# Performance work log

Hardware: AMD Instinct MI355X
Metric: run time of the kernel (lower is better)

Reference implementation:

```python
import math
import jax
import jax.numpy as jnp
from jax import lax

D_MODEL = 1024
BATCH = 2
SEQ = 16384
DEPTH = 2

GRID_W = 64
CTX_LEN = 256
HEAD_DIM = 64
N_BRANCH = 4
BRANCH_W = D_MODEL // N_BRANCH
BLOCK = 128
WINDOW = 128
ROPE_THETA = 10000.0
EPS = 1e-6
D_FF = 2816
N_SUB = 3
POOL_WINDOWS = (2, 4, 8, 16)
POOL_GROUP = BRANCH_W // len(POOL_WINDOWS)
WIN_HEADS = BRANCH_W // HEAD_DIM
WIN_KV_HEADS = WIN_HEADS // 2
GLB_HEADS = BRANCH_W // HEAD_DIM
GLB_KV_HEADS = GLB_HEADS // 2
SSM_GROUP = 16
SSM_GROUPS = BRANCH_W // SSM_GROUP
SSM_STATE = 64

O_KB = 0
O_VB = O_KB + WIN_KV_HEADS * HEAD_DIM
O_UC = O_VB + WIN_KV_HEADS * HEAD_DIM
O_KD = O_UC + BRANCH_W
O_VD = O_KD + GLB_KV_HEADS * HEAD_DIM
CTX_COLS = O_VD + GLB_KV_HEADS * HEAD_DIM
O_QB = CTX_COLS
O_QD = O_QB + WIN_HEADS * HEAD_DIM
O_XA = O_QD + GLB_HEADS * HEAD_DIM
O_GATE = O_XA + BRANCH_W
IN_W = O_GATE + N_BRANCH * D_MODEL


def rms_norm(x, g):
    x32 = x.astype(jnp.float32)
    y = x32 * lax.rsqrt(jnp.mean(x32 * x32, axis=-1, keepdims=True) + EPS)
    return (y * g.astype(jnp.float32)).astype(x.dtype)


def modulate(h, shift, scale):
    return h * (1.0 + scale) + shift


def swiglu(h, w_in, w_out):
    gate, up = jnp.split(h @ w_in, 2, axis=-1)
    return (jax.nn.silu(gate) * up) @ w_out


def split_heads(z, n_heads):
    return z.reshape(z.shape[:-1] + (n_heads, HEAD_DIM))


def rope_tables(rows):
    n_freq = HEAD_DIM // 4
    row = jnp.repeat(jnp.arange(rows), GRID_W)
    col = jnp.tile(jnp.arange(GRID_W), rows)
    inv = ROPE_THETA ** (-jnp.arange(n_freq, dtype=jnp.float32) / n_freq)
    ang = jnp.stack([row, col], axis=-1).astype(jnp.float32)[..., None] * inv
    return jnp.cos(ang), jnp.sin(ang)


def apply_rope(x, cos, sin):
    xs = x.astype(jnp.float32).reshape(x.shape[:-1] + (2, 2, HEAD_DIM // 4))
    x1, x2 = xs[..., 0, :], xs[..., 1, :]
    c = cos[None, :, None]
    s = sin[None, :, None]
    out = jnp.stack([x1 * c - x2 * s, x2 * c + x1 * s], axis=-2)
    return out.reshape(x.shape).astype(x.dtype)


def multi_scale_pool(xa, w_pool, pool_scale):
    b, n, _ = xa.shape
    xg = xa.astype(jnp.float32).reshape(b, n, len(POOL_WINDOWS), POOL_GROUP)
    csum = jnp.concatenate([jnp.zeros((b, 1, len(POOL_WINDOWS), POOL_GROUP), jnp.float32),
                            jnp.cumsum(xg, axis=1)], axis=1)
    t = jnp.arange(n)
    pooled = []
    for gi, w in enumerate(POOL_WINDOWS):
        lo = jnp.clip(t - w // 2, 0, n)
        hi = jnp.clip(t - w // 2 + w, 0, n)
        cg = csum[:, :, gi]
        pooled.append((cg[:, hi] - cg[:, lo]) / (hi - lo).astype(jnp.float32)[:, None])
    diff = jnp.stack(pooled, axis=2) - xg
    y = jnp.einsum('bngc,gcd->bngd', diff, w_pool.astype(jnp.float32))
    return (y.reshape(b, n, BRANCH_W) * pool_scale.astype(jnp.float32)).astype(xa.dtype)


def window_attention(q, k, v, kc, vc, sink):
    b, n, h, dh = q.shape
    kvh = k.shape[2]
    g = h // kvh
    nb = n // BLOCK
    n_ctx = kc.shape[1]
    qb = q.reshape(b, nb, BLOCK, kvh, g, dh)
    pad = ((0, 0), (BLOCK, BLOCK), (0, 0), (0, 0))

    def band(z):
        zp = jnp.pad(z, pad).reshape(b, nb + 2, BLOCK, kvh, dh)
        return jnp.concatenate([zp[:, :-2], zp[:, 1:-1], zp[:, 2:]], axis=2)

    kw, vw = band(k), band(v)
    scale = dh ** -0.5
    s_lat = jnp.einsum('bnqhgd,bnkhd->bnhgqk', qb, kw, preferred_element_type=jnp.float32) * scale
    rel = (jnp.arange(3 * BLOCK)[None, :] - BLOCK) - jnp.arange(BLOCK)[:, None]
    kpos = jnp.arange(nb)[:, None] * BLOCK - BLOCK + jnp.arange(3 * BLOCK)[None, :]
    mask = (jnp.abs(rel) <= WINDOW)[None] & ((kpos >= 0) & (kpos < n))[:, None, :]
    s_lat = jnp.where(mask[None, :, None, None], s_lat, -jnp.inf)
    s_ctx = jnp.einsum('bnqhgd,bchd->bnhgqc', qb, kc, preferred_element_type=jnp.float32) * scale
    sink_col = jnp.broadcast_to(sink.astype(jnp.float32).reshape(1, 1, kvh, g, 1, 1), s_lat.shape[:-1] + (1,))
    p = jax.nn.softmax(jnp.concatenate([s_lat, s_ctx, sink_col], axis=-1), axis=-1)
    p_lat = p[..., :3 * BLOCK].astype(v.dtype)
    p_ctx = p[..., 3 * BLOCK:3 * BLOCK + n_ctx].astype(v.dtype)
    o = (jnp.einsum('bnhgqk,bnkhd->bnqhgd', p_lat, vw)
         + jnp.einsum('bnhgqc,bchd->bnqhgd', p_ctx, vc))
    return o.reshape(b, n, h * dh)


def context_attention(q, k, v, sink):
    b, c, h, dh = q.shape
    kvh = k.shape[2]
    g = h // kvh
    s = jnp.einsum('bqhgd,bkhd->bhgqk', q.reshape(b, c, kvh, g, dh), k,
                   preferred_element_type=jnp.float32) * dh ** -0.5
    if sink is not None:
        sink_col = jnp.broadcast_to(sink.astype(jnp.float32).reshape(1, kvh, g, 1, 1), s.shape[:-1] + (1,))
        s = jnp.concatenate([s, sink_col], axis=-1)
    p = jax.nn.softmax(s, axis=-1)[..., :k.shape[1]]
    o = jnp.einsum('bhgqk,bkhd->bqhgd', p.astype(v.dtype), v)
    return o.reshape(b, c, h * dh)


def global_attention(q, k_all, v_all):
    b, n, h, dh = q.shape
    kvh = k_all.shape[2]
    g = h // kvh
    nb = n // BLOCK
    qb = jnp.moveaxis(q.reshape(b, nb, BLOCK, kvh, g, dh), 1, 0)
    scale = dh ** -0.5

    def one_block(qblk):
        s = jnp.einsum('bqhgd,bkhd->bhgqk', qblk, k_all, preferred_element_type=jnp.float32) * scale
        p = jax.nn.softmax(s, axis=-1)
        return jnp.einsum('bhgqk,bkhd->bqhgd', p.astype(v_all.dtype), v_all)

    o = lax.map(one_block, qb)
    return jnp.moveaxis(o, 0, 1).reshape(b, n, h * dh)


def s5_discretize(a_re, a_im, log_dt, b_re, b_im):
    lam = lax.complex(a_re.astype(jnp.float32), a_im.astype(jnp.float32))
    dt = jnp.exp(log_dt.astype(jnp.float32))[:, None]
    lam_bar = jnp.exp(lam * dt)
    b_mat = lax.complex(b_re.astype(jnp.float32), b_im.astype(jnp.float32))
    return lam_bar, ((lam_bar - 1.0) / lam)[..., None] * b_mat


def _ssm_combine(e_i, e_j):
    a_i, b_i = e_i
    a_j, b_j = e_j
    return a_j * a_i, a_j * b_i + b_j


def s5_scan(u, lam_bar, b_bar, h0):
    bu = jnp.einsum('btgh,gph->btgp', u.astype(jnp.complex64), b_bar)
    bu = bu.at[:, 0].add(lam_bar * h0)
    a = jnp.broadcast_to(lam_bar, bu.shape)
    _, states = lax.associative_scan(_ssm_combine, (a, bu), axis=1)
    return states


def s5_readout(states, c_re, c_im):
    return (jnp.einsum('btgp,ghp->btgh', states.real, c_re.astype(jnp.float32))
            - jnp.einsum('btgp,ghp->btgh', states.imag, c_im.astype(jnp.float32)))


def s5_output(y, u, d_skip, w_glu):
    b, n = y.shape[:2]
    y = (y + d_skip.astype(jnp.float32).reshape(SSM_GROUPS, SSM_GROUP) * u).reshape(b, n, BRANCH_W)
    z = jax.nn.gelu(y) @ w_glu.astype(jnp.float32)
    return z[..., :BRANCH_W] * jax.nn.sigmoid(z[..., BRANCH_W:])


def maybe_flip(z, rev):
    return jnp.flip(z, axis=1) if rev else z


def s5_branch(u_lat, u_ctx, a_re, a_im, log_dt, b_re, b_im, c_re, c_im, d_skip, w_glu, with_ctx_out):
    b, n, _ = u_lat.shape
    ul = u_lat.astype(jnp.float32).reshape(b, n, SSM_GROUPS, SSM_GROUP)
    uc = u_ctx.astype(jnp.float32).reshape(b, u_ctx.shape[1], SSM_GROUPS, SSM_GROUP)
    h_zero = jnp.zeros((b, SSM_GROUPS, SSM_STATE), jnp.complex64)
    ys_lat, ys_ctx = [], []
    for d in range(2):
        rev = d == 1
        lam_bar, b_bar = s5_discretize(a_re[d], a_im[d], log_dt[d], b_re[d], b_im[d])
        st_ctx = s5_scan(maybe_flip(uc, rev), lam_bar, b_bar, h_zero)
        st_lat = s5_scan(maybe_flip(ul, rev), lam_bar, b_bar, st_ctx[:, -1])
        ys_lat.append(maybe_flip(s5_readout(st_lat, c_re[d], c_im[d]), rev))
        if with_ctx_out:
            ys_ctx.append(maybe_flip(s5_readout(st_ctx, c_re[d], c_im[d]), rev))
    y_lat = s5_output(ys_lat[0] + ys_lat[1], ul, d_skip, w_glu).astype(u_lat.dtype)
    if not with_ctx_out:
        return y_lat, None
    y_ctx = s5_output(ys_ctx[0] + ys_ctx[1], uc, d_skip, w_glu).astype(u_ctx.dtype)
    return y_lat, y_ctx


def merge_branches(branches, gate_logits, w_branch, w_out):
    g = jax.nn.sigmoid(gate_logits.reshape(gate_logits.shape[:-1] + (N_BRANCH, D_MODEL)))
    terms = [g[..., k, :] * (y_k @ w_branch[k]) for k, y_k in enumerate(branches)]
    return sum(terms[1:], terms[0]) @ w_out


def token_mixer(h, hc, cos, sin, w_in, sink, qk_g, pool_w, pool_scale, a_re, a_im, log_dt,
                b_re, b_im, c_re, c_im, d_skip, w_glu, w_branch, w_out, with_ctx_out):
    p = h @ w_in
    pc = hc @ (w_in if with_ctx_out else w_in[:, :CTX_COLS])
    q_g, k_g = qk_g[0], qk_g[1]
    k_win_c = split_heads(pc[..., O_KB:O_VB], WIN_KV_HEADS)
    v_win_c = split_heads(pc[..., O_VB:O_UC], WIN_KV_HEADS)
    k_glb_c = rms_norm(split_heads(pc[..., O_KD:O_VD], GLB_KV_HEADS), k_g)
    v_glb_c = split_heads(pc[..., O_VD:CTX_COLS], GLB_KV_HEADS)
    y_a = multi_scale_pool(p[..., O_XA:O_GATE], pool_w, pool_scale)
    q_win = apply_rope(split_heads(p[..., O_QB:O_QD], WIN_HEADS), cos, sin)
    k_win = apply_rope(split_heads(p[..., O_KB:O_VB], WIN_KV_HEADS), cos, sin)
    v_win = split_heads(p[..., O_VB:O_UC], WIN_KV_HEADS)
    y_b = window_attention(q_win, k_win, v_win, k_win_c, v_win_c, sink)
    y_c, y_c_ctx = s5_branch(p[..., O_UC:O_KD], pc[..., O_UC:O_KD], a_re, a_im, log_dt,
                             b_re, b_im, c_re, c_im, d_skip, w_glu, with_ctx_out)
    q_glb = apply_rope(rms_norm(split_heads(p[..., O_QD:O_XA], GLB_HEADS), q_g), cos, sin)
    k_glb = apply_rope(rms_norm(split_heads(p[..., O_KD:O_VD], GLB_KV_HEADS), k_g), cos, sin)
    v_glb = split_heads(p[..., O_VD:CTX_COLS], GLB_KV_HEADS)
    y_d = global_attention(q_glb, jnp.concatenate([k_glb_c, k_glb], axis=1),
                           jnp.concatenate([v_glb_c, v_glb], axis=1))
    y = merge_branches((y_a, y_b, y_c, y_d), p[..., O_GATE:], w_branch, w_out)
    if not with_ctx_out:
# ... rest of the reference not shown
```

## Files before the change

kernel.hip:

```cpp
#include <hip/hip_cooperative_groups.h>
#include <hip/hip_runtime.h>
#include <cstdio>
#include <cstdint>
namespace pg8 {
#define PG8_LAS __attribute__((address_space(3)))
typedef unsigned short bf16_t;
typedef short bf16x8 __attribute__((ext_vector_type(8)));
typedef float f32x4 __attribute__((ext_vector_type(4)));
typedef unsigned u32x4 __attribute__((ext_vector_type(4)));
constexpr int BM = 256, BK = 64, HALF = 128, HTB = HALF * BK * 2  , STAGE_BYTES = 8 * HTB, NXCD = 8, WGM = 8;

__host__ __device__ __forceinline__ int lds_byte(int r, int c) { const int st = (r >> 4) * 2 + (c >> 5), rr = r & 15, cc = c & 31, ob = rr * 64 + cc * 2; return st * 1024 + (ob ^ (((ob >> 9) & 1) << 5)); }
__host__ __device__ __forceinline__ void stage_rc(int b, int& R, int& C) { const int st = b / 1024, sb = b % 1024, swz = sb ^ (((sb >> 9) & 1) << 5); R = (st >> 1) * 16 + swz / 64; C = (st & 1) * 32 + (swz % 64) / 2; }
__host__ __device__ __forceinline__ int perm32(int rho) { const int n = rho >> 4, i = rho & 15; return 8 * (i >> 2) + 4 * n + (i & 3); }

struct Unit { int pm, pn, k0; };
struct Gemm { const bf16_t* A; const bf16_t* Bt; int M, N, K, ld; };

struct StaticOrder {
    int nM, nN, nwg, G, c;
    __host__ __device__ void init(int M, int N, int G_, int c_) { nM = M / BM; nN = N / BM; nwg = nM * nN; G = G_; c = c_; }
    __host__ __device__ bool next(int i, Unit& u) const {
        const long L = (long)i * G + c; if (L >= nwg) return false;
        int wgid = (int)L; { const int q = nwg / NXCD, r = nwg % NXCD, xcd = wgid % NXCD, off = wgid / NXCD; wgid = (xcd < r ? xcd * (q + 1) : r * (q + 1) + (xcd - r) * q) + off; }
// ... 345 lines not shown
  #undef KROW
  #undef DMA_V
  #undef CMASK
  #undef START
  #undef RESC
  #undef ROT
}
constexpr int ATTN_LDS_BYTES=LDS_BYTES;
#undef SBAR
#undef WAIT_BAR
}
constexpr int NWAVES = 8;
constexpr int DM = 1024, NBATCH = 2, SEQ = 16384, CTXL = 256, TOK = SEQ + CTXL  , MR = NBATCH * TOK  ;
constexpr int DFF = 2816, NSUBMOD = 9216, DEPTH = 2;
constexpr float EPS = 1e-6f, LOG2E = 1.4426950408889634f;
constexpr int S5L = 32, S5ROWS = 1280  , S5CH = MR / S5L  , S5K = 768;

typedef unsigned short bf16;
typedef unsigned v4u __attribute__((ext_vector_type(4)));
typedef float f32x4 __attribute__((ext_vector_type(4)));
#define LAS __attribute__((address_space(3)))
#define LDS_WAIT() asm volatile("s_waitcnt lgkmcnt(0)" ::: "memory")
__device__ __forceinline__ unsigned f2bf(float f) { unsigned u = __builtin_bit_cast(unsigned, f); return (u + 0x7fffu + ((u >> 16) & 1u)) >> 16; }
__device__ __forceinline__ unsigned pk2(float lo, float hi) { return f2bf(lo) | (f2bf(hi) << 16); }
__device__ __forceinline__ float bf2f(unsigned short h) { return __builtin_bit_cast(float, (unsigned)h << 16); }
__device__ __forceinline__ float sigm(float x) { return __builtin_amdgcn_rcpf(1.0f + __builtin_amdgcn_exp2f(-x * LOG2E)); }

constexpr size_t MiB = 1u << 20;
constexpr size_t WS_MOD = 1 * MiB, WS_XC = 2 * MiB;
constexpr size_t WS_W1T = 4 * MiB, WS_W2T = 26 * MiB, WS_WINT = 37 * MiB, WS_WBT = 48 * MiB, WS_WOT = 50 * MiB, WS_WGT = 52 * MiB, WS_WPT = 52 * MiB + 256 * 1024;
constexpr size_t WS_BTY = 53 * MiB, WS_BTE = 65 * MiB, WS_E = 71 * MiB, WS_A2 = 91 * MiB, WS_HN = 121 * MiB, WS_T = 186 * MiB;
constexpr size_t WS_R = 251 * MiB;
constexpr size_t WS_HID = WS_R, WS_GS = WS_R, WS_Q = WS_R + 65 * MiB, WS_K = WS_Q + 65 * MiB / 2, WS_V = WS_K + 65 * MiB / 4, WS_XA = WS_V + 65 * MiB / 4, WS_G = WS_XA + 65 * MiB / 4,
                 WS_DIFF = WS_G + 65 * MiB / 4, WS_Y4 = WS_DIFF + 65 * MiB / 4, WS_END = WS_Y4 + 65 * MiB;
static_assert(WS_END <= 512 * MiB && WS_HID + (size_t)MR * DFF * 2 <= WS_Y4 + 65 * MiB, "ws map");
constexpr int RING_BYTES = 131072, LDS_BYTES = 147456;

struct Args { const float* in[26]; float* out; unsigned char* ws; int ph_lo, ph_hi; };
struct Frame { LAS unsigned char* lds; int lane, wave, vcu, G; };
typedef const volatile __attribute__((address_space(4))) unsigned long long karg_t;
__device__ __forceinline__ unsigned long long karg(int i) { return ((karg_t*)__builtin_amdgcn_kernarg_segment_ptr())[i]; }
#define AIN(i) ((const float*)karg(i))
#define AOUT ((float*)karg(26))
#define AWS ((unsigned char*)karg(27))
#define WSP(T, off) ((T*)(AWS + (off)))

__device__ __forceinline__ float* xrow_ptr(float* lat, float* ctxp, int r) { const int b = r / TOK, i = r - b * TOK; return i < CTXL ? ctxp + (size_t)(b * CTXL + i) * DM : lat + (size_t)(b * SEQ + i - CTXL) * DM; }

using pg8::f32x4; using pg8::Unit; using pg8::bf16_t; using pg8::cvt_pk_bf16; using pg8::u32x4;
#define EPI_ARGS const pg8::f32x4 (&acc)[2][2][4][2], const pg8::Unit& u, int wr, int wc, int fr_, int fq_
#define EPI_PIN int fr = fr_, fq = fq_; asm volatile("" : "+v"(fr), "+v"(fq));
struct EpiSwiglu { static constexpr bool PERM = true, AFTER_DRAIN = false; bf16_t* H;
    __device__ __forceinline__ void operator()(EPI_ARGS) const { EPI_PIN
        const int row0 = u.pm * 256 + wr * 64 + fr, hc = u.pn * 128 + wc * 32 + 8 * fq;
#pragma unroll
        for (int ai = 0; ai < 2; ++ai)
#pragma unroll
            for (int m = 0; m < 4; ++m) { bf16_t* rowp = H + (size_t)(row0 + ai * 128 + m * 16) * DFF + hc; float v[8];
#pragma unroll
                for (int n = 0; n < 2; ++n)
#pragma unroll
                    for (int j = 0; j < 4; ++j) { const float g = acc[ai][0][m][n][j], up = acc[ai][1][m][n][j]; v[n * 4 + j] = g * sigm(g) * up; }
                u32x4 w; w.x = cvt_pk_bf16(v[0], v[1]); w.y = cvt_pk_bf16(v[2], v[3]); w.z = cvt_pk_bf16(v[4], v[5]); w.w = cvt_pk_bf16(v[6], v[7]); *(u32x4*)rowp = w; }
    }
};
struct EpiResid { static constexpr bool PERM = true, AFTER_DRAIN = false; const float* src_lat; const float* src_ctx; float* dst_lat; float* dst_ctx; const float* gate; float sc;
    __device__ __forceinline__ void operator()(EPI_ARGS) const { EPI_PIN
        const int b = u.pm / 65, tq = u.pm - b * 65; const bool isc = tq == 0;
        const size_t off = isc ? (size_t)b * CTXL * DM : ((size_t)b * SEQ + (size_t)(tq - 1) * 256) * DM;
        const float* sp = (isc ? src_ctx : src_lat) + off; float* dp = (isc ? dst_ctx : dst_lat) + off;
        const float* gp = gate + (isc ? 2 : b) * NSUBMOD; const int col0 = u.pn * 256 + wc * 32 + 8 * fq;
        f32x4 gv[2][2];
#pragma unroll
        for (int bj = 0; bj < 2; ++bj)
#pragma unroll
            for (int n = 0; n < 2; ++n) gv[bj][n] = *(const f32x4*)(gp + col0 + bj * 128 + 4 * n) * sc;
#pragma unroll
        for (int ai = 0; ai < 2; ++ai)
#pragma unroll
            for (int m = 0; m < 4; ++m) { const size_t ro = (size_t)(ai * 128 + wr * 64 + m * 16 + fr) * DM + col0;
#pragma unroll
                for (int bj = 0; bj < 2; ++bj)
#pragma unroll
                    for (int n = 0; n < 2; ++n) { const f32x4 xv = *(const f32x4*)(sp + ro + bj * 128 + 4 * n); *(f32x4*)(dp + ro + bj * 128 + 4 * n) = xv + gv[bj][n] * acc[ai][bj][m][n]; } }
    }
};
__device__ __forceinline__ u32x4 pack8(const f32x4& a, const f32x4& b) { u32x4 w; w.x = cvt_pk_bf16(a[0], a[1]); w.y = cvt_pk_bf16(a[2], a[3]); w.z = cvt_pk_bf16(b[0], b[1]); w.w = cvt_pk_bf16(b[2], b[3]); return w; }
struct EpiRoute { static constexpr bool PERM = true, AFTER_DRAIN = false; bf16_t *Q, *K, *V, *A2, *XA;
    __device__ __forceinline__ void operator()(EPI_ARGS) const { EPI_PIN
        const int row0 = u.pm * 256 + wr * 64 + fr, cl = wc * 32 + 8 * fq;
        bf16_t* base; int ldc, coff = 0;
        if (u.pn == 0) { base = Q; ldc = 512; } else if (u.pn == 1) { base = Q; ldc = 512; coff = 256; } else if (u.pn == 2) { base = K; ldc = 256; } else if (u.pn == 3) { base = V; ldc = 256; } else { base = XA; ldc = 256; }
#pragma unroll
        for (int ai = 0; ai < 2; ++ai)
#pragma unroll
            for (int m = 0; m < 4; ++m) { const int row = row0 + ai * 128 + m * 16;
#pragma unroll
                for (int bj = 0; bj < 2; ++bj) { const u32x4 w = pack8(acc[ai][bj][m][0], acc[ai][bj][m][1]); const int c = bj * 128 + cl;
                    if (u.pn == 4) { const int g = c >> 4, h0 = c & 15; *(u32x4*)(A2 + ((size_t)g * S5ROWS + (row >> 5)) * S5K + (row & 31) * 16 + h0) = w; }
                    else *(u32x4*)(base + (size_t)row * ldc + coff + c) = w; } }
    }
};
struct EpiGate { static constexpr bool PERM = true, AFTER_DRAIN = false; bf16_t* GS;
    __device__ __forceinline__ void operator()(EPI_ARGS) const { EPI_PIN
        const int row0 = u.pm * 256 + wr * 64 + fr, col0 = u.pn * 256 + wc * 32 + 8 * fq;
#pragma unroll
        for (int ai = 0; ai < 2; ++ai)
#pragma unroll
            for (int m = 0; m < 4; ++m)
#pragma unroll
                for (int bj = 0; bj < 2; ++bj) { f32x4 a = acc[ai][bj][m][0], b = acc[ai][bj][m][1];
#pragma unroll
                    for (int j = 0; j < 4; ++j) { a[j] = sigm(a[j]); b[j] = sigm(b[j]); }
                    *(u32x4*)(GS + (size_t)(row0 + ai * 128 + m * 16) * DM + col0 + bj * 128) = pack8(a, b); }
    }
};
template <bool FIRST> struct EpiMerge { static constexpr bool PERM = true, AFTER_DRAIN = false; const bf16_t* GS; bf16_t* T;
    __device__ __forceinline__ void operator()(EPI_ARGS) const { EPI_PIN
        const int row0 = u.pm * 256 + wr * 64 + fr, col0 = u.pn * 256 + wc * 32 + 8 * fq;
#pragma unroll
        for (int ai = 0; ai < 2; ++ai)
#pragma unroll
            for (int m = 0; m < 4; ++m)
#pragma unroll
                for (int bj = 0; bj < 2; ++bj) { const size_t o = (size_t)(row0 + ai * 128 + m * 16) * DM + col0 + bj * 128;
                    const u32x4 g = *(const u32x4*)(GS + o); u32x4 t = {0u, 0u, 0u, 0u}; if (!FIRST) t = *(const u32x4*)(T + o);
                    f32x4 a = acc[ai][bj][m][0], b = acc[ai][bj][m][1];
#pragma unroll
                    for (int q = 0; q < 2; ++q) { const unsigned gw = g[q], tw = t[q], gw2 = g[q + 2], tw2 = t[q + 2];
                        a[2 * q] = __builtin_bit_cast(float, tw << 16) + (__builtin_bit_cast(float, gw << 16)) * a[2 * q]; a[2 * q + 1] = __builtin_bit_cast(float, tw & 0xffff0000u) + (__builtin_bit_cast(float, gw & 0xffff0000u)) * a[2 * q + 1];
                        b[2 * q] = __builtin_bit_cast(float, tw2 << 16) + (__builtin_bit_cast(float, gw2 << 16)) * b[2 * q]; b[2 * q + 1] = __builtin_bit_cast(float, tw2 & 0xffff0000u) + (__builtin_bit_cast(float, gw2 & 0xffff0000u)) * b[2 * q + 1]; }
                    *(u32x4*)(T + o) = pack8(a, b); }
    }
};
struct EpiPlain { static constexpr bool PERM = true, AFTER_DRAIN = false; bf16_t* O; int ldc;
    __device__ __forceinline__ void operator()(EPI_ARGS) const { EPI_PIN
        const int row0 = u.pm * 256 + wr * 64 + fr, col0 = u.pn * 256 + wc * 32 + 8 * fq;
#pragma unroll
        for (int ai = 0; ai < 2; ++ai)
#pragma unroll
            for (int m = 0; m < 4; ++m)
#pragma unroll
                for (int bj = 0; bj < 2; ++bj) *(u32x4*)(O + (size_t)(row0 + ai * 128 + m * 16) * ldc + col0 + bj * 128) = pack8(acc[ai][bj][m][0], acc[ai][bj][m][1]);
    }
};
struct EpiGlu { static constexpr bool PERM = true, AFTER_DRAIN = false; bf16_t* O;
    __device__ __forceinline__ void operator()(EPI_ARGS) const { EPI_PIN
        const int row0 = u.pm * 256 + wr * 64 + fr, col0 = u.pn * 128 + wc * 32 + 8 * fq;
#pragma unroll
        for (int ai = 0; ai < 2; ++ai)
#pragma unroll
            for (int m = 0; m < 4; ++m) { f32x4 a = acc[ai][0][m][0], b = acc[ai][0][m][1]; const f32x4 ga = acc[ai][1][m][0], gb = acc[ai][1][m][1];
#pragma unroll
                for (int j = 0; j < 4; ++j) { a[j] *= sigm(ga[j]); b[j] *= sigm(gb[j]); }
                *(u32x4*)(O + (size_t)(row0 + ai * 128 + m * 16) * 256 + col0) = pack8(a, b); }
    }
};
struct EpiF32 { static constexpr bool PERM = true, AFTER_DRAIN = false; float* O;
    __device__ __forceinline__ void operator()(EPI_ARGS) const { EPI_PIN
// ... 17 lines not shown
#pragma unroll
            for (int m = 0; m < 4; ++m) { const int cidx = i * 256 + ai * 128 + wr * 64 + m * 16 + fr;
                if (cidx < S5CH) {
#pragma unroll
                    for (int bj = 0; bj < 2; ++bj) { const int c = jn * 256 + bj * 128 + wc * 32 + 8 * fq, jo = c >> 4, h0 = c & 15; f32x4 a = acc[ai][bj][m][0], b = acc[ai][bj][m][1];
#pragma unroll
                        for (int j = 0; j < 4; ++j) { a[j] = gelu_tanh(a[j]); b[j] = gelu_tanh(b[j]); }
                        *(u32x4*)(Gb + (size_t)(cidx * S5L + jo) * 256 + g * 16 + h0) = pack8(a, b); } } }
    }
};
struct RowOrder { pg8::StaticOrder so; bool skip;
    __device__ void init(int N, int G, int c, bool skip_) { skip = skip_; so.init(skip_ ? NBATCH * SEQ : MR, N, G, c); }
    __device__ bool next(int i, Unit& u) const { if (!so.next(i, u)) return false; if (skip) u.pm = u.pm + 1 + (u.pm >> 6); return true; }
    __device__ __forceinline__ void a_ready(const Unit&) const {}
    __device__ __forceinline__ void done(const Unit&) const {}
};
struct CtxSliceOrder { int nsl, G, c;
    __device__ bool next(int i, Unit& u) const { const int L = i * G + c; if (L >= 8 * nsl) return false; const int t = L / nsl, sl = L - t * nsl; u.pm = (t >> 2) ? 65 : 0; u.pn = t & 3; u.k0 = sl * 256; return true; }
    __device__ __forceinline__ void a_ready(const Unit&) const {}
    __device__ __forceinline__ void done(const Unit&) const {}
};
struct EpiPart { static constexpr bool PERM = true, AFTER_DRAIN = false; float* P;
    __device__ __forceinline__ void operator()(EPI_ARGS) const { EPI_PIN
        const int sl = u.k0 >> 8, bb = u.pm ? 1 : 0; float* base = P + ((size_t)(sl * 2 + bb) * 256 + wr * 64 + fr) * DM + u.pn * 256 + wc * 32 + 8 * fq;
#pragma unroll
        for (int ai = 0; ai < 2; ++ai)
#pragma unroll
            for (int m = 0; m < 4; ++m)
#pragma unroll
                for (int bj = 0; bj < 2; ++bj)
#pragma unroll
                    for (int n = 0; n < 2; ++n) *(f32x4*)(base + (size_t)(ai * 128 + m * 16) * DM + bj * 128 + 4 * n) = acc[ai][bj][m][n];
    }
};
struct S5Order { int ncol, G, c;
    __device__ bool next(int i, Unit& u) const { const int L = i * G + c; if (L >= 80 * ncol) return false; const int g = L / (5 * ncol), rem = L - g * 5 * ncol; u.pm = g * 5 + rem / ncol; u.pn = g * ncol + rem % ncol; u.k0 = 0; return true; }
    __device__ __forceinline__ void a_ready(const Unit&) const {}
    __device__ __forceinline__ void done(const Unit&) const {}
};
__device__ __forceinline__ float shx(float v, int o, int lane) { return __builtin_bit_cast(float, __builtin_amdgcn_ds_bpermute((lane ^ o) << 2, __builtin_bit_cast(int, v))); }
__device__ __forceinline__ float wave_sum(float v, int lane) {
#pragma unroll
    for (int o = 1; o < 64; o <<= 1) v += shx(v, o, lane);
    return v;
}
__device__ __forceinline__ void tr_item(const float* W, int K, int ldw, int src_c0, bf16* WT, int dst_r0, int k0, LAS float* scr, int lane) {
    float tv[32];
#pragma unroll
    for (int i = 0; i < 32; ++i) { const int kk = 2 * i + (lane >> 5); tv[i] = W[(size_t)(k0 + kk) * ldw + src_c0 + (lane & 31)]; }
#pragma unroll
    for (int i = 0; i < 32; ++i) { const int kk = 2 * i + (lane >> 5); scr[kk * 33 + (lane & 31)] = tv[i]; }
    LDS_WAIT(); asm volatile("" ::: "memory");
    const int c = lane & 7;
#pragma unroll
    for (int j = 0; j < 4; ++j) { const int n = (lane >> 3) + 8 * j; const LAS float* s = scr + (8 * c) * 33 + n;
        v4u o; o.x = pk2(s[0 * 33], s[1 * 33]); o.y = pk2(s[2 * 33], s[3 * 33]); o.z = pk2(s[4 * 33], s[5 * 33]); o.w = pk2(s[6 * 33], s[7 * 33]);
        *(v4u*)(WT + (size_t)(dst_r0 + n) * K + k0 + 8 * c) = o; }
    LDS_WAIT(); asm volatile("" ::: "memory");
}
constexpr int CONV_ITEMS = 2 * 2816 + 2 * 1408 + 2816 + 4 * 128 + 512 + 64;
__device__ __forceinline__ void conv_item(Frame& F, int l, int it, LAS float* scr) {
    int r = it; const int lane = F.lane;
    if (r < 5632) { const int f = r / 2816; r -= f * 2816; const int kb = r / 176, n0 = (r % 176) * 32, pn = n0 >> 8, bj = (n0 >> 7) & 1, q = n0 & 127;
        tr_item(AIN(7) + (size_t)(l * 2 + f) * DM * 5632, DM, 5632, bj * DFF + 128 * pn + q, WSP(bf16, WS_W1T) + (size_t)f * 5632 * DM, n0, kb * 64, scr, lane); return; } r -= 5632;
    if (r < 2816) { const int f = r / 1408; r -= f * 1408; const int kb = r / 32, n0 = (r % 32) * 32;
        tr_item(AIN(8) + (size_t)(l * 2 + f) * DFF * DM, DFF, DM, n0, WSP(bf16, WS_W2T) + (size_t)f * DM * DFF, n0, kb * 64, scr, lane); return; } r -= 2816;
    if (r < 2816) { const int kb = r / 176, n0 = (r % 176) * 32; int src;
        if (n0 >= 1536) src = n0; else { const int t = n0 >> 8, off = n0 & 255;
            src = t == 0 ? 768 + off : t == 1 ? 1024 + off : t == 2 ? (off < 128 ? off : 512 + off - 128) : t == 3 ? (off < 128 ? 128 + off : 640 + off - 128) : t == 4 ? 256 + off : 1280 + off; }
        tr_item(AIN(9) + (size_t)l * DM * 5632, DM, 5632, src, WSP(bf16, WS_WINT), n0, kb * 64, scr, lane); return; } r -= 2816;
    if (r < 512) { const int k = r / 128; r -= k * 128; const int kb = r / 32, n0 = (r % 32) * 32;
        tr_item(AIN(23) + (size_t)(l * 4 + k) * 256 * DM, 256, DM, n0, WSP(bf16, WS_WBT) + (size_t)k * DM * 256, n0, kb * 64, scr, lane); return; } r -= 512;
    if (r < 512) { const int kb = r / 32, n0 = (r % 32) * 32;
        tr_item(AIN(24) + (size_t)l * DM * DM, DM, DM, n0, WSP(bf16, WS_WOT), n0, kb * 64, scr, lane); return; } r -= 512;
    { const int kb = r / 16, n0 = (r % 16) * 32, pn = n0 >> 8, bj = (n0 >> 7) & 1, q = n0 & 127;
        tr_item(AIN(22) + (size_t)l * 256 * 512, 256, 512, bj * 256 + 128 * pn + q, WSP(bf16, WS_WGT), n0, kb * 64, scr, lane); }
}
__device__ __forceinline__ void s5_table_item(Frame& F, int l, int item4, LAS float* scr) {
    const int item = item4 >> 2, qt = item4 & 3; const int g = item >> 5, j = item & 31, lane = F.lane, p = lane;
    bf16* BtY = WSP(bf16, WS_BTY) + (size_t)g * 512 * S5K; bf16* BtE = WSP(bf16, WS_BTE) + (size_t)g * 256 * S5K;
    float lre[2], lim[2], cfr[2], cfi[2], are[2], aim[2], dtv[2];
#pragma unroll
    for (int d = 0; d < 2; ++d) { const int ix = ((l * 2 + d) * 16 + g) * 64 + p; are[d] = AIN(14)[ix]; aim[d] = AIN(15)[ix]; dtv[d] = expf(AIN(16)[(l * 2 + d) * 16 + g]);
        const float mg = expf(are[d] * dtv[d]); float sn, cs; sincosf(aim[d] * dtv[d], &sn, &cs); const float br = mg * cs - 1.0f, bi = mg * sn; const float den = 1.0f / (are[d] * are[d] + aim[d] * aim[d]);
        cfr[d] = (br * are[d] + bi * aim[d]) * den; cfi[d] = (bi * are[d] - br * aim[d]) * den; }
#define LAMPOW(d, e, outr, outi) do { const float mg_ = expf(are[d] * dtv[d] * (float)(e)); float sn_, cs_; sincosf(aim[d] * dtv[d] * (float)(e), &sn_, &cs_); outr = mg_ * cs_; outi = mg_ * sn_; } while (0)
#pragma unroll
    for (int d = 0; d < 2; ++d) { float pr, pi; LAMPOW(d, j, pr, pi); scr[(d * 64 + p) * 2] = pr * cfr[d] - pi * cfi[d]; scr[(d * 64 + p) * 2 + 1] = pr * cfi[d] + pi * cfr[d]; }
    LDS_WAIT(); asm volatile("" ::: "memory");
    const int hi_ = lane & 15;
    { const int i2 = qt; const int ho = (lane >> 4) + 4 * i2; float kv[2];
#pragma unroll
        for (int d = 0; d < 2; ++d) { const float* cr = AIN(19) + (((size_t)(l * 2 + d) * 16 + g) * 16 + ho) * 64; const float* ci = AIN(20) + (((size_t)(l * 2 + d) * 16 + g) * 16 + ho) * 64;
            const float* br = AIN(17) + ((size_t)(l * 2 + d) * 16 + g) * 64 * 16 + hi_; const float* bi = AIN(18) + ((size_t)(l * 2 + d) * 16 + g) * 64 * 16 + hi_; float s = 0.f;
#pragma unroll 16
            for (int pp = 0; pp < 64; ++pp) { const float zr = scr[(d * 64 + pp) * 2], zi = scr[(d * 64 + pp) * 2 + 1], b_r = br[pp * 16], b_i = bi[pp * 16];
                const float wr_ = zr * b_r - zi * b_i, wi_ = zr * b_i + zi * b_r; s += cr[pp] * wr_ - ci[pp] * wi_; }
            kv[d] = s; }
        if (j == 0) { const float v = kv[0] + kv[1] + (ho == hi_ ? AIN(21)[l * 256 + g * 16 + ho] : 0.f);
            for (int q = 0; q < 32; ++q) BtY[(size_t)(q * 16 + ho) * S5K + q * 16 + hi_] = (bf16)f2bf(v); }
        else { const bf16 vf = (bf16)f2bf(kv[0]), vb = (bf16)f2bf(kv[1]);
            for (int q = 0; q + j < 32; ++q) { BtY[(size_t)((q + j) * 16 + ho) * S5K + q * 16 + hi_] = vf; BtY[(size_t)(q * 16 + ho) * S5K + (q + j) * 16 + hi_] = vb; } }
    }
    { const int d = qt >> 1; float pr, pi; LAMPOW(d, (d == 0 ? j + 1 : S5L - j), pr, pi);
#pragma unroll
        for (int ho = (qt & 1) * 8; ho < (qt & 1) * 8 + 8; ++ho) { const size_t ci_ = (((size_t)(l * 2 + d) * 16 + g) * 16 + ho) * 64 + p; const float c_r = AIN(19)[ci_], c_i = AIN(20)[ci_];
            bf16* row = BtY + (size_t)(j * 16 + ho) * S5K + 512 + d * 128; row[p] = (bf16)f2bf(c_r * pr - c_i * pi); row[64 + p] = (bf16)f2bf(-(c_r * pi + c_i * pr)); } }
    { const int d = qt >> 1, hh0 = (qt & 1) * 8; float pr, pi; LAMPOW(d, (d == 0 ? S5L - 1 - j : j), pr, pi); const float zr = pr * cfr[d] - pi * cfi[d], zi = pr * cfi[d] + pi * cfr[d];
        const size_t bi_ = (((size_t)(l * 2 + d) * 16 + g) * 64 + p) * 16 + hh0; unsigned wre[4], wim[4];
#pragma unroll
        for (int h4 = 0; h4 < 2; ++h4) { const f32x4 b_r = *(const f32x4*)(AIN(17) + bi_ + 4 * h4), b_i = *(const f32x4*)(AIN(18) + bi_ + 4 * h4);
// ... 180 lines not shown
    nloc = mine > 0u ? mine : 1u; nx = cnt > 0u ? cnt : 1u;
}

__device__ __forceinline__ void xcd_barrier(const XcdBarrier& b) {
    asm volatile("s_waitcnt vmcnt(0)" ::: "memory");
    __syncthreads();
    if (threadIdx.x == 0) {
        unsigned* bar = b.bar;
        __builtin_amdgcn_s_waitcnt(0);
        unsigned nloc = b.st[0], nx = b.st[1];
        if (nloc == 0u) { xcd_barrier_complete(bar, b.x, nloc, nx); b.st[0] = nloc; b.st[1] = nx; }
        const unsigned old = xb_add(&bar[XB_XSUB(b.x)], 1u);
        const unsigned gen = old / nloc;
        if (old + 1u == (gen + 1u) * nloc) {
            __builtin_amdgcn_fence(__ATOMIC_RELEASE, "agent");
            asm volatile("s_waitcnt vmcnt(0)" ::: "memory");
            const unsigned og = xb_add(&bar[XB_TOP], 1u);
            const unsigned tg = og / nx;
            if (og + 1u == (tg + 1u) * nx) xb_add(&bar[XB_TOPGEN], 1u);
            else XB_SPIN(xb_ld(&bar[XB_TOPGEN]) == tg, bar);
            __builtin_amdgcn_fence(__ATOMIC_ACQUIRE, "agent");
            xb_add(&bar[XB_XGEN(b.x)], 1u);
            asm volatile("s_waitcnt vmcnt(0)" ::: "memory");
        } else {
            XB_SPIN(xb_ld(&bar[XB_XGEN(b.x)]) == gen, bar);
            __builtin_amdgcn_fence(__ATOMIC_ACQUIRE, "agent");
            asm volatile("s_waitcnt vmcnt(0)" ::: "memory");
        }
    }
    __syncthreads();
}

constexpr size_t WS_BAR = 16384;
#ifndef MK_SPLIT
#define MK_SPLIT 0
#endif
constexpr int N_PHASES = 2 + DEPTH * 14 + 1;
__global__ void __launch_bounds__(NWAVES * 64, 2) mk_fwd(Args args) {
    extern __shared__ __attribute__((aligned(16))) unsigned char lds[];
    Frame F;
    F.lds = (LAS unsigned char*)lds; F.lane = 0; F.wave = __builtin_amdgcn_readfirstlane(threadIdx.x >> 6);
    F.G = gridDim.x; { const int bx = blockIdx.x; F.vcu = (F.G % 8 == 0) ? (bx % 8) * (F.G / 8) + bx / 8 : bx; }
    { volatile LAS unsigned* st_ = (volatile LAS unsigned*)(F.lds + RING_BYTES + 512); if (threadIdx.x < 2) st_[threadIdx.x] = 0u; __syncthreads();
      (void)xcd_barrier_post((unsigned*)(AWS + WS_BAR), st_); }
    const int lo = args.ph_lo, hi = args.ph_hi; int ph = 0;
#ifndef ONLY_MASK
#define ONLY_MASK 0xffffffffu
#endif
#define SEL(n) ((ONLY_MASK >> (n)) & 1u)
#define PH_BEGIN if (lo <= ph && ph < hi) { { int l_; asm volatile("v_mbcnt_lo_u32_b32 %0, -1, 0\n\tv_mbcnt_hi_u32_b32 %0, -1, %0" : "=v"(l_)); F.lane = l_; }
#define PH_END   if (ph + 1 < hi) { asm volatile("s_waitcnt vmcnt(0) lgkmcnt(0)" ::: "memory");   \
        if (hi < 0) cg::this_grid().sync();   \
        else { XcdBarrier xb_; xb_.bar = (unsigned*)(AWS + WS_BAR); xb_.x = xb_xcc_id(); xb_.st = (volatile LAS unsigned*)(F.lds + RING_BYTES + 512); xcd_barrier(xb_); } } } ++ph;
#define GEMM(EPI, SCHEDT, A_, B_, K_, S_, E_) pg8::gemm_phase<EPI, SCHEDT, true, true>(F.lds, pg8::Gemm{(const pg8::bf16_t*)(A_), (const pg8::bf16_t*)(B_), 0, 0, (K_), (K_)}, S_, E_, F.wave * 64 + F.lane)
#define GEMM_P4(EPI, SCHEDT, A_, B_, K_, S_, E_) pg8::gemm_phase<EPI, SCHEDT, true, false>(F.lds, pg8::Gemm{(const pg8::bf16_t*)(A_), (const pg8::bf16_t*)(B_), 0, 0, (K_), (K_)}, S_, E_, F.wave * 64 + F.lane)
#define GEMML(EPI, SCHEDT, A_, B_, K_, LD_, S_, E_) pg8::gemm_phase<EPI, SCHEDT, true, true>(F.lds, pg8::Gemm{(const pg8::bf16_t*)(A_), (const pg8::bf16_t*)(B_), 0, 0, (K_), (LD_)}, S_, E_, F.wave * 64 + F.lane)
    float* XC = WSP(float, WS_XC);
    PH_BEGIN if (SEL(1)) { prep_layer(F, 0); __syncthreads(); mod_phase(F); } PH_END
#pragma unroll 1
    for (int l = 0; l < DEPTH; ++l) {
        const bool last = (l == DEPTH - 1);
        const float* MODl = WSP(float, WS_MOD) + (size_t)l * 3 * NSUBMOD;
        const float* srcL = l == 0 ? AIN(0) : AOUT; const float* srcC = l == 0 ? AIN(2) : XC;
        PH_BEGIN if (SEL(2)) { if (l > 0) { prep_layer(F, l); } if (l > 0) norm_phase(F, l, 0, srcL, srcC, WSP(float, WS_Y4), 11, WSP(float, WS_MOD) + (size_t)(l - 1) * 3 * NSUBMOD + 2 * 3072 + 2048 + 2 * NSUBMOD, 0.5f, XC, XC); else norm_phase(F, l, 0, srcL, srcC); } PH_END
#pragma unroll 1
        for (int f = 0; f < 2; ++f) {
            if (f == 1) {
                PH_BEGIN if (SEL(3)) { { RowOrder S; S.init(1536, F.G, (int)blockIdx.x, false); EpiRoute E{WSP(bf16_t, WS_Q), WSP(bf16_t, WS_K), WSP(bf16_t, WS_V), WSP(bf16_t, WS_A2), WSP(bf16_t, WS_XA)};
                    GEMM(EpiRoute, RowOrder, WSP(bf16, WS_HN), WSP(bf16, WS_WINT), DM, S, E); } } PH_END
                PH_BEGIN if (SEL(4)) { { post_phase(F, l); S5Order S{1, F.G, (int)blockIdx.x}; EpiF32 E{WSP(float, WS_E)}; GEMM(EpiF32, S5Order, WSP(bf16, WS_A2), WSP(bf16, WS_BTE), S5K, S, E); } } PH_END
                PH_BEGIN if (SEL(5)) { { s5_carry_phase(F, l); RowOrder S; S.init(256, F.G, (int)blockIdx.x, last); EpiPlain E{WSP(bf16_t, WS_Y4), 256}; GEMM(EpiPlain, RowOrder, WSP(bf16, WS_DIFF), WSP(bf16, WS_WPT), 256, S, E); } } PH_END
                PH_BEGIN if (SEL(6)) { { S5Order S{2, F.G, (int)blockIdx.x}; EpiS5Y E{WSP(bf16_t, WS_G)}; GEMM(EpiS5Y, S5Order, WSP(bf16, WS_A2), WSP(bf16, WS_BTY), S5K, S, E); } } PH_END
                PH_BEGIN if (SEL(7)) { { RowOrder S; S.init(512, F.G, (int)blockIdx.x, last); EpiGlu E{WSP(bf16_t, WS_Y4) + (size_t)2 * MR * 256}; GEMM(EpiGlu, RowOrder, WSP(bf16, WS_G), WSP(bf16, WS_WGT), 256, S, E);
                    attn_phase(F, l, (char*)lds); } } PH_END
                PH_BEGIN if (SEL(8)) { { RowOrder S; S.init(DM, F.G, (int)blockIdx.x, last);
#pragma unroll 1
                    for (int k = 0; k < 4; ++k) { EpiGate Eg{WSP(bf16_t, WS_GS)}; GEMM(EpiGate, RowOrder, WSP(bf16, WS_HN), WSP(bf16, WS_WINT) + (size_t)(1536 + k * 1024) * DM, DM, S, Eg);
                        const bf16* Ak = WSP(bf16, WS_Y4) + (size_t)k * MR * 256; const bf16* Bk = WSP(bf16, WS_WBT) + (size_t)k * DM * 256;
                        if (k == 0) { EpiMerge<true> Em{WSP(bf16_t, WS_GS), WSP(bf16_t, WS_T)}; GEMM_P4(EpiMerge<true>, RowOrder, Ak, Bk, 256, S, Em); }
                        else { EpiMerge<false> Em{WSP(bf16_t, WS_GS), WSP(bf16_t, WS_T)}; GEMM_P4(EpiMerge<false>, RowOrder, Ak, Bk, 256, S, Em); } } } } PH_END
                PH_BEGIN if (SEL(9)) { { RowOrder S; S.init(DM, F.G, (int)blockIdx.x, true); EpiResid E{AOUT, XC, AOUT, XC, MODl + 1 * 3072 + 2048, 1.0f}; GEMM(EpiResid, RowOrder, WSP(bf16, WS_T), WSP(bf16, WS_WOT), DM, S, E); }
                    if (!last) { CtxSliceOrder S{4, F.G, (int)blockIdx.x}; EpiPart E{WSP(float, WS_Y4)}; GEMML(EpiPart, CtxSliceOrder, WSP(bf16, WS_T), WSP(bf16, WS_WOT), 256, DM, S, E); } } PH_END
                PH_BEGIN if (SEL(10)) { if (!last) norm_phase(F, l, 2, AOUT, XC, WSP(float, WS_Y4), 4, MODl + 1 * 3072 + 2048 + 2 * NSUBMOD, 1.0f, XC, XC); else norm_phase(F, l, 2, AOUT, XC); } PH_END
            }
            PH_BEGIN if (SEL(11)) { { RowOrder S; S.init(5632, F.G, (int)blockIdx.x, last && f == 1); EpiSwiglu E{WSP(bf16_t, WS_HID)}; GEMM(EpiSwiglu, RowOrder, WSP(bf16, WS_HN), WSP(bf16, WS_W1T) + (size_t)f * 5632 * DM, DM, S, E); } } PH_END
            PH_BEGIN if (SEL(12)) { { RowOrder S; S.init(DM, F.G, (int)blockIdx.x, true); const bool first = (l == 0 && f == 0);
                EpiResid E{first ? AIN(0) : AOUT, first ? AIN(2) : XC, AOUT, XC, MODl + (f == 0 ? 0 : 2) * 3072 + 2048, 0.5f};
                GEMM(EpiResid, RowOrder, WSP(bf16, WS_HID), WSP(bf16, WS_W2T) + (size_t)f * DM * DFF, DFF, S, E); }
                if (!(last && f == 1)) { CtxSliceOrder S{11, F.G, (int)blockIdx.x}; EpiPart E{WSP(float, WS_Y4)}; GEMML(EpiPart, CtxSliceOrder, WSP(bf16, WS_HID), WSP(bf16, WS_W2T) + (size_t)f * DM * DFF, 256, DFF, S, E); } } PH_END
            if (f == 0) { PH_BEGIN if (SEL(13)) { norm_phase(F, l, 1, AOUT, XC, WSP(float, WS_Y4), 11, MODl + 0 * 3072 + 2048 + 2 * NSUBMOD, 0.5f, l == 0 ? AIN(2) : XC, XC); } PH_END }
        }
    }
    PH_BEGIN if (SEL(14)) { final_norm_phase(F); } PH_END
}

extern "C" void kernel_launch(void* const* d_in, const int* in_sizes, int n_in, void* d_out, int out_size, void* d_ws, size_t ws_size, hipStream_t stream) {
    static int grid = 0;
    if (grid == 0) {
        int dev = 0, cus = 0, per_cu = 0;
        if (n_in != 26 || ws_size < WS_END) { fprintf(stderr, "kernel_launch: unexpected inputs (n_in %d, ws %zu < %zu)\n", n_in, ws_size, (size_t)WS_END); grid = -1; return; }
        hipGetDevice(&dev); hipDeviceGetAttribute(&cus, hipDeviceAttributeMultiprocessorCount, dev);
        hipFuncSetAttribute((const void*)mk_fwd, hipFuncAttributeMaxDynamicSharedMemorySize, LDS_BYTES);
        hipOccupancyMaxActiveBlocksPerMultiprocessor(&per_cu, (const void*)mk_fwd, NWAVES * 64, LDS_BYTES);
        if (per_cu < 1) { fprintf(stderr, "kernel_launch: occupancy query says %d blocks per CU\n", per_cu); per_cu = 1; }
        (void)hipGetLastError();
        grid = cus * per_cu;
    }
    if (grid < 0) return;
    Args a{};
    for (int i = 0; i < 26; ++i) a.in[i] = (const float*)d_in[i];
    a.out = (float*)d_out; a.ws = (unsigned char*)d_ws;
#if MK_SPLIT
    for (int p = 0; p < N_PHASES; ++p) { a.ph_lo = p; a.ph_hi = p + 1; hipLaunchKernelGGL(mk_fwd, dim3(grid), dim3(NWAVES * 64), LDS_BYTES, stream, a); }
// ... 9 lines not shown
```

Before: 5.841 ms.

## Split context-row gate GEMMs into in-projection phase and merge separately

The sigmoid gate GEMM tiles for the context rows are moved out of the merge phase and into the in-projection phase through a new tile order. Their results go to a dedicated scratch buffer, and the merge phase now covers only latent rows, with a small separate context-tile pass that reads those precomputed gates. This aims to fill idle workgroups in the in-projection phase and shrink the critical merge phase. It also moves a grid sync out of the per-phase macro and adds a scalar-register pin on an S5 table item.

```diff
diff --git a/kernel.hip b/kernel.hip
--- a/kernel.hip
+++ b/kernel.hip
@@ -401,7 +401,7 @@
 constexpr size_t WS_BTY = 53 * MiB, WS_BTE = 65 * MiB, WS_E = 71 * MiB, WS_A2 = 91 * MiB, WS_HN = 121 * MiB, WS_T = 186 * MiB;
 constexpr size_t WS_R = 251 * MiB;
 constexpr size_t WS_HID = WS_R, WS_GS = WS_R, WS_Q = WS_R + 65 * MiB, WS_K = WS_Q + 65 * MiB / 2, WS_V = WS_K + 65 * MiB / 4, WS_XA = WS_V + 65 * MiB / 4, WS_G = WS_XA + 65 * MiB / 4,
-                 WS_DIFF = WS_G + 65 * MiB / 4, WS_Y4 = WS_DIFF + 65 * MiB / 4, WS_END = WS_Y4 + 65 * MiB;
+                 WS_DIFF = WS_G + 65 * MiB / 4, WS_Y4 = WS_DIFF + 65 * MiB / 4, WS_GSC = 495 * MiB  , WS_END = 499 * MiB;
 static_assert(WS_END <= 512 * MiB && WS_HID + (size_t)MR * DFF * 2 <= WS_Y4 + 65 * MiB, "ws map");
 constexpr int RING_BYTES = 131072, LDS_BYTES = 147456;
 
@@ -455,9 +455,21 @@
     }
 };
 __device__ __forceinline__ u32x4 pack8(const f32x4& a, const f32x4& b) { u32x4 w; w.x = cvt_pk_bf16(a[0], a[1]); w.y = cvt_pk_bf16(a[2], a[3]); w.z = cvt_pk_bf16(b[0], b[1]); w.w = cvt_pk_bf16(b[2], b[3]); return w; }
-struct EpiRoute { static constexpr bool PERM = true, AFTER_DRAIN = false; bf16_t *Q, *K, *V, *A2, *XA;
+struct EpiRoute { static constexpr bool PERM = true, AFTER_DRAIN = false; bf16_t *Q, *K, *V, *A2, *XA, *GSC;
     __device__ __forceinline__ void operator()(EPI_ARGS) const { EPI_PIN
         const int row0 = u.pm * 256 + wr * 64 + fr, cl = wc * 32 + 8 * fq;
+        if (u.pn >= 6) {
+            const int k = (u.pn - 6) >> 2, ct = (u.pn - 6) & 3; bf16_t* g0 = GSC + ((size_t)(k * 512 + (u.pm ? 256 : 0) + wr * 64 + fr)) * DM + ct * 256 + cl;
+#pragma unroll
+            for (int ai = 0; ai < 2; ++ai)
+#pragma unroll
+                for (int m = 0; m < 4; ++m)
+#pragma unroll
+                    for (int bj = 0; bj < 2; ++bj) { f32x4 a = acc[ai][bj][m][0], b = acc[ai][bj][m][1];
+#pragma unroll
+                        for (int j = 0; j < 4; ++j) { a[j] = sigm(a[j]); b[j] = sigm(b[j]); }
+                        *(u32x4*)(g0 + (size_t)(ai * 128 + m * 16) * DM + bj * 128) = pack8(a, b); }
+            return; }
         bf16_t* base; int ldc, coff = 0;
         if (u.pn == 0) { base = Q; ldc = 512; } else if (u.pn == 1) { base = Q; ldc = 512; coff = 256; } else if (u.pn == 2) { base = K; ldc = 256; } else if (u.pn == 3) { base = V; ldc = 256; } else { base = XA; ldc = 256; }
 #pragma unroll
@@ -484,16 +496,16 @@
                     *(u32x4*)(GS + (size_t)(row0 + ai * 128 + m * 16) * DM + col0 + bj * 128) = pack8(a, b); }
     }
 };
-template <bool FIRST> struct EpiMerge { static constexpr bool PERM = true, AFTER_DRAIN = false; const bf16_t* GS; bf16_t* T;
+template <bool FIRST, bool CTX = false> struct EpiMerge { static constexpr bool PERM = true, AFTER_DRAIN = false; const bf16_t* GS; bf16_t* T;
     __device__ __forceinline__ void operator()(EPI_ARGS) const { EPI_PIN
-        const int row0 = u.pm * 256 + wr * 64 + fr, col0 = u.pn * 256 + wc * 32 + 8 * fq;
+        const int row0 = u.pm * 256 + wr * 64 + fr, col0 = u.pn * 256 + wc * 32 + 8 * fq, grow0 = CTX ? (u.pm ? 256 : 0) + wr * 64 + fr : row0;
 #pragma unroll
         for (int ai = 0; ai < 2; ++ai)
 #pragma unroll
             for (int m = 0; m < 4; ++m)
 #pragma unroll
                 for (int bj = 0; bj < 2; ++bj) { const size_t o = (size_t)(row0 + ai * 128 + m * 16) * DM + col0 + bj * 128;
-                    const u32x4 g = *(const u32x4*)(GS + o); u32x4 t = {0u, 0u, 0u, 0u}; if (!FIRST) t = *(const u32x4*)(T + o);
+                    const u32x4 g = *(const u32x4*)(GS + (size_t)(grow0 + ai * 128 + m * 16) * DM + col0 + bj * 128); u32x4 t = {0u, 0u, 0u, 0u}; if (!FIRST) t = *(const u32x4*)(T + o);
                     f32x4 a = acc[ai][bj][m][0], b = acc[ai][bj][m][1];
 #pragma unroll
                     for (int q = 0; q < 2; ++q) { const unsigned gw = g[q], tw = t[q], gw2 = g[q + 2], tw2 = t[q + 2];
@@ -577,6 +589,17 @@
 #pragma unroll
                     for (int n = 0; n < 2; ++n) *(f32x4*)(base + (size_t)(ai * 128 + m * 16) * DM + bj * 128 + 4 * n) = acc[ai][bj][m][n];
     }
+};
+struct InprojOrder { RowOrder ro; int nct, G, c;
+    __device__ void init(int G_, int c_, int nct_) { ro.init(1536, G_, c_, true); nct = nct_; G = G_; c = c_; }
+    __device__ bool next(int i, Unit& u) const { if (ro.next(i, u)) return true; const int idx = i * G + c - 768; if (idx < 0 || idx >= 2 * nct) return false; const int t = idx >= nct ? 1 : 0; u.pm = t ? 65 : 0; u.pn = idx - t * nct; u.k0 = 0; return true; }
+    __device__ __forceinline__ void a_ready(const Unit&) const {}
+    __device__ __forceinline__ void done(const Unit&) const {}
+};
+struct CtxTileOrder { int G, c;
+    __device__ bool next(int i, Unit& u) const { const int L = i * G + c; if (L >= 8) return false; u.pm = (L >> 2) ? 65 : 0; u.pn = L & 3; u.k0 = 0; return true; }
+    __device__ __forceinline__ void a_ready(const Unit&) const {}
+    __device__ __forceinline__ void done(const Unit&) const {}
 };
 struct S5Order { int ncol, G, c;
     __device__ bool next(int i, Unit& u) const { const int L = i * G + c; if (L >= 80 * ncol) return false; const int g = L / (5 * ncol), rem = L - g * 5 * ncol; u.pm = g * 5 + rem / ncol; u.pn = g * ncol + rem % ncol; u.k0 = 0; return true; }
@@ -622,6 +645,7 @@
         tr_item(AIN(22) + (size_t)l * 256 * 512, 256, 512, bj * 256 + 128 * pn + q, WSP(bf16, WS_WGT), n0, kb * 64, scr, lane); }
 }
 __device__ __forceinline__ void s5_table_item(Frame& F, int l, int item4, LAS float* scr) {
+    asm volatile("" : "+s"(item4));
     const int item = item4 >> 2, qt = item4 & 3; const int g = item >> 5, j = item & 31, lane = F.lane, p = lane;
     bf16* BtY = WSP(bf16, WS_BTY) + (size_t)g * 512 * S5K; bf16* BtE = WSP(bf16, WS_BTE) + (size_t)g * 256 * S5K;
     float lre[2], lim[2], cfr[2], cfi[2], are[2], aim[2], dtv[2];
@@ -868,6 +892,7 @@
 }
 
 constexpr size_t WS_BAR = 16384;
+using EpiMergeCT = EpiMerge<true, true>; using EpiMergeCF = EpiMerge<false, true>;
 #ifndef MK_SPLIT
 #define MK_SPLIT 0
 #endif
@@ -880,14 +905,14 @@
     { volatile LAS unsigned* st_ = (volatile LAS unsigned*)(F.lds + RING_BYTES + 512); if (threadIdx.x < 2) st_[threadIdx.x] = 0u; __syncthreads();
       (void)xcd_barrier_post((unsigned*)(AWS + WS_BAR), st_); }
     const int lo = args.ph_lo, hi = args.ph_hi; int ph = 0;
+    if (hi < 0) cg::this_grid().sync();
 #ifndef ONLY_MASK
 #define ONLY_MASK 0xffffffffu
 #endif
 #define SEL(n) ((ONLY_MASK >> (n)) & 1u)
 #define PH_BEGIN if (lo <= ph && ph < hi) { { int l_; asm volatile("v_mbcnt_lo_u32_b32 %0, -1, 0\n\tv_mbcnt_hi_u32_b32 %0, -1, %0" : "=v"(l_)); F.lane = l_; }
 #define PH_END   if (ph + 1 < hi) { asm volatile("s_waitcnt vmcnt(0) lgkmcnt(0)" ::: "memory");   \
-        if (hi < 0) cg::this_grid().sync();   \
-        else { XcdBarrier xb_; xb_.bar = (unsigned*)(AWS + WS_BAR); xb_.x = xb_xcc_id(); xb_.st = (volatile LAS unsigned*)(F.lds + RING_BYTES + 512); xcd_barrier(xb_); } } } ++ph;
+        { XcdBarrier xb_; xb_.bar = (unsigned*)(AWS + WS_BAR); xb_.x = xb_xcc_id(); xb_.st = (volatile LAS unsigned*)(F.lds + RING_BYTES + 512); xcd_barrier(xb_); } } } ++ph;
 #define GEMM(EPI, SCHEDT, A_, B_, K_, S_, E_) pg8::gemm_phase<EPI, SCHEDT, true, true>(F.lds, pg8::Gemm{(const pg8::bf16_t*)(A_), (const pg8::bf16_t*)(B_), 0, 0, (K_), (K_)}, S_, E_, F.wave * 64 + F.lane)
 #define GEMM_P4(EPI, SCHEDT, A_, B_, K_, S_, E_) pg8::gemm_phase<EPI, SCHEDT, true, false>(F.lds, pg8::Gemm{(const pg8::bf16_t*)(A_), (const pg8::bf16_t*)(B_), 0, 0, (K_), (K_)}, S_, E_, F.wave * 64 + F.lane)
 #define GEMML(EPI, SCHEDT, A_, B_, K_, LD_, S_, E_) pg8::gemm_phase<EPI, SCHEDT, true, true>(F.lds, pg8::Gemm{(const pg8::bf16_t*)(A_), (const pg8::bf16_t*)(B_), 0, 0, (K_), (LD_)}, S_, E_, F.wave * 64 + F.lane)
@@ -902,19 +927,21 @@
 #pragma unroll 1
         for (int f = 0; f < 2; ++f) {
             if (f == 1) {
-                PH_BEGIN if (SEL(3)) { { RowOrder S; S.init(1536, F.G, (int)blockIdx.x, false); EpiRoute E{WSP(bf16_t, WS_Q), WSP(bf16_t, WS_K), WSP(bf16_t, WS_V), WSP(bf16_t, WS_A2), WSP(bf16_t, WS_XA)};
-                    GEMM(EpiRoute, RowOrder, WSP(bf16, WS_HN), WSP(bf16, WS_WINT), DM, S, E); } } PH_END
+                PH_BEGIN if (SEL(3)) { { InprojOrder S; S.init(F.G, (int)blockIdx.x, last ? 6 : 22); EpiRoute E{WSP(bf16_t, WS_Q), WSP(bf16_t, WS_K), WSP(bf16_t, WS_V), WSP(bf16_t, WS_A2), WSP(bf16_t, WS_XA), WSP(bf16_t, WS_GSC)};
+                    GEMM(EpiRoute, InprojOrder, WSP(bf16, WS_HN), WSP(bf16, WS_WINT), DM, S, E); } } PH_END
                 PH_BEGIN if (SEL(4)) { { post_phase(F, l); S5Order S{1, F.G, (int)blockIdx.x}; EpiF32 E{WSP(float, WS_E)}; GEMM(EpiF32, S5Order, WSP(bf16, WS_A2), WSP(bf16, WS_BTE), S5K, S, E); } } PH_END
                 PH_BEGIN if (SEL(5)) { { s5_carry_phase(F, l); RowOrder S; S.init(256, F.G, (int)blockIdx.x, last); EpiPlain E{WSP(bf16_t, WS_Y4), 256}; GEMM(EpiPlain, RowOrder, WSP(bf16, WS_DIFF), WSP(bf16, WS_WPT), 256, S, E); } } PH_END
                 PH_BEGIN if (SEL(6)) { { S5Order S{2, F.G, (int)blockIdx.x}; EpiS5Y E{WSP(bf16_t, WS_G)}; GEMM(EpiS5Y, S5Order, WSP(bf16, WS_A2), WSP(bf16, WS_BTY), S5K, S, E); } } PH_END
                 PH_BEGIN if (SEL(7)) { { RowOrder S; S.init(512, F.G, (int)blockIdx.x, last); EpiGlu E{WSP(bf16_t, WS_Y4) + (size_t)2 * MR * 256}; GEMM(EpiGlu, RowOrder, WSP(bf16, WS_G), WSP(bf16, WS_WGT), 256, S, E);
                     attn_phase(F, l, (char*)lds); } } PH_END
-                PH_BEGIN if (SEL(8)) { { RowOrder S; S.init(DM, F.G, (int)blockIdx.x, last);
+                PH_BEGIN if (SEL(8)) { { RowOrder S; S.init(DM, F.G, (int)blockIdx.x, true); CtxTileOrder SC{F.G, (int)blockIdx.x};
 #pragma unroll 1
                     for (int k = 0; k < 4; ++k) { EpiGate Eg{WSP(bf16_t, WS_GS)}; GEMM(EpiGate, RowOrder, WSP(bf16, WS_HN), WSP(bf16, WS_WINT) + (size_t)(1536 + k * 1024) * DM, DM, S, Eg);
-                        const bf16* Ak = WSP(bf16, WS_Y4) + (size_t)k * MR * 256; const bf16* Bk = WSP(bf16, WS_WBT) + (size_t)k * DM * 256;
-                        if (k == 0) { EpiMerge<true> Em{WSP(bf16_t, WS_GS), WSP(bf16_t, WS_T)}; GEMM_P4(EpiMerge<true>, RowOrder, Ak, Bk, 256, S, Em); }
-                        else { EpiMerge<false> Em{WSP(bf16_t, WS_GS), WSP(bf16_t, WS_T)}; GEMM_P4(EpiMerge<false>, RowOrder, Ak, Bk, 256, S, Em); } } } } PH_END
+                        const bf16* Ak = WSP(bf16, WS_Y4) + (size_t)k * MR * 256; const bf16* Bk = WSP(bf16, WS_WBT) + (size_t)k * DM * 256; const bf16_t* Gc = WSP(bf16_t, WS_GSC) + (size_t)k * 512 * DM;
+                        if (k == 0) { EpiMerge<true> Em{WSP(bf16_t, WS_GS), WSP(bf16_t, WS_T)}; GEMM_P4(EpiMerge<true>, RowOrder, Ak, Bk, 256, S, Em);
+                            if (!last) { EpiMerge<true, true> Ec{Gc, WSP(bf16_t, WS_T)}; GEMM_P4(EpiMergeCT, CtxTileOrder, Ak, Bk, 256, SC, Ec); } }
+                        else { EpiMerge<false> Em{WSP(bf16_t, WS_GS), WSP(bf16_t, WS_T)}; GEMM_P4(EpiMerge<false>, RowOrder, Ak, Bk, 256, S, Em);
+                            if (!last) { EpiMerge<false, true> Ec{Gc, WSP(bf16_t, WS_T)}; GEMM_P4(EpiMergeCF, CtxTileOrder, Ak, Bk, 256, SC, Ec); } } } } } PH_END
                 PH_BEGIN if (SEL(9)) { { RowOrder S; S.init(DM, F.G, (int)blockIdx.x, true); EpiResid E{AOUT, XC, AOUT, XC, MODl + 1 * 3072 + 2048, 1.0f}; GEMM(EpiResid, RowOrder, WSP(bf16, WS_T), WSP(bf16, WS_WOT), DM, S, E); }
                     if (!last) { CtxSliceOrder S{4, F.G, (int)blockIdx.x}; EpiPart E{WSP(float, WS_Y4)}; GEMML(EpiPart, CtxSliceOrder, WSP(bf16, WS_T), WSP(bf16, WS_WOT), 256, DM, S, E); } } PH_END
                 PH_BEGIN if (SEL(10)) { if (!last) norm_phase(F, l, 2, AOUT, XC, WSP(float, WS_Y4), 4, MODl + 1 * 3072 + 2048 + 2 * NSUBMOD, 1.0f, XC, XC); else norm_phase(F, l, 2, AOUT, XC); } PH_END
```

Result: no change. 5.787 ms (-0.9%).
